# Performance work log

Measured on AMD Instinct MI355X. Metric: run time of the kernel, lower is better.

Reference implementation:

```python
"""Hybrid decoder layer with parallel head groups (Hymba-style integration).

One layer, causal at every position:
  h   = RMSNorm(x)
  P   = h @ W_in                         single combined projection, columns partitioned:
        [ pool channels (1024) | q (8x128) | k (8x128) | v (8x128) ]
  A   = multi-scale causal pooling mixer on the pool channels (4 groups, windows 2/4/8/16,
        trailing mean minus token, per-group linear map, per-channel scale)
  B   = dilated sliding-window attention, 8 heads, patterns (128,1),(512,4),(2048,16),
        keys gathered by stride, ALiBi penalty, branches merged by softmax denominators
  x   = x + concat(RMSNorm(A), RMSNorm(B)) @ W_out
  x   = x + relu(RMSNorm(x) @ W_up)^2 @ W_down
  out = RMSNorm(x)
Input x: (BATCH, SEQ, D_MODEL) float32. Output: (BATCH, SEQ, D_MODEL).
"""
import jax, jax.numpy as jnp
from jax import lax

D_MODEL = 2048
BATCH = 2
SEQ = 16384
DEPTH = 1

MIX_WIDTH = D_MODEL
POOL_WIDTH = MIX_WIDTH // 2
POOL_WINDOWS = (2, 4, 8, 16)
POOL_GROUP = POOL_WIDTH // len(POOL_WINDOWS)
ATTN_WIDTH = MIX_WIDTH - POOL_WIDTH
HEAD_DIM = 128
N_HEADS = ATTN_WIDTH // HEAD_DIM
DILATED_PATTERNS = ((128, 1), (512, 4), (2048, 16))
MAX_WINDOW = max(w for w, _ in DILATED_PATTERNS)
Q_BLOCK = 128
IN_WIDTH = POOL_WIDTH + 3 * ATTN_WIDTH
D_FF = 4 * D_MODEL
NORM_EPS = 1e-6


def rmsnorm(x, g):
    xf = x.astype(jnp.float32)
    y = xf * lax.rsqrt(jnp.mean(xf * xf, axis=-1, keepdims=True) + NORM_EPS)
    return (y * g.astype(jnp.float32)).astype(x.dtype)


def alibi_slopes():
    return 2.0 ** (-8.0 * jnp.arange(1, N_HEADS + 1, dtype=jnp.float32) / N_HEADS)


def pool_mixer(u, pool_w, pool_scale):
    B, S, _ = u.shape
    uf = u.astype(jnp.float32)
    cs = jnp.cumsum(uf, axis=1)
    pos = jnp.arange(1, S + 1, dtype=jnp.float32)[None, :, None]
    diffs = []
    for g, w in enumerate(POOL_WINDOWS):
        c = cs[..., g * POOL_GROUP:(g + 1) * POOL_GROUP]
        trailing = c - jnp.pad(c, ((0, 0), (w, 0), (0, 0)))[:, :S]
        mean = trailing / jnp.minimum(pos, float(w))
        diffs.append(mean - uf[..., g * POOL_GROUP:(g + 1) * POOL_GROUP])
    d = jnp.stack(diffs, axis=2).astype(u.dtype)
    y = jnp.einsum('bsgc,gcf->bsgf', d, pool_w).reshape(B, S, POOL_WIDTH)
    return y * pool_scale


def dilated_attention(q, k, v, slopes):
    B, S, H, Dh = q.shape
    scale = Dh ** -0.5
    kp = jnp.pad(k, ((0, 0), (MAX_WINDOW, 0), (0, 0), (0, 0)))
    vp = jnp.pad(v, ((0, 0), (MAX_WINDOW, 0), (0, 0), (0, 0)))
    qi = jnp.arange(Q_BLOCK)

    def block(b0):
        qb = lax.dynamic_slice_in_dim(q, b0, Q_BLOCK, axis=1).astype(jnp.float32) * scale
        kwin = lax.dynamic_slice_in_dim(kp, b0, Q_BLOCK + MAX_WINDOW, axis=1)
        vwin = lax.dynamic_slice_in_dim(vp, b0, Q_BLOCK + MAX_WINDOW, axis=1)
        ms, dens, nums = [], [], []
        for window, dil in DILATED_PATTERNS:
            dist = jnp.arange(window // dil + 1) * dil
            idx = qi[:, None] + MAX_WINDOW - dist[None, :]
            valid = (b0 + qi)[:, None] >= dist[None, :]
            kg = jnp.take(kwin, idx, axis=1).astype(jnp.float32)
            vg = jnp.take(vwin, idx, axis=1).astype(jnp.float32)
            s = jnp.einsum('bqhd,bqjhd->bqhj', qb, kg)
            s = s - slopes[:, None] * dist.astype(jnp.float32)[None, :]
            s = jnp.where(valid[None, :, None, :], s, -jnp.inf)
            m = jnp.max(s, axis=-1)
            p = jnp.exp(s - m[..., None])
            ms.append(m)
            dens.append(jnp.sum(p, axis=-1))
            nums.append(jnp.einsum('bqhj,bqjhd->bqhd', p, vg))
        m_all = jnp.stack(ms)
        w = jnp.exp(m_all - jnp.max(m_all, axis=0))
        den = jnp.sum(w * jnp.stack(dens), axis=0)
        num = jnp.sum(w[..., None] * jnp.stack(nums), axis=0)
        return num / den[..., None]

    starts = jnp.arange(S // Q_BLOCK) * Q_BLOCK
    out = lax.map(block, starts)
    return out.transpose(1, 0, 2, 3, 4).reshape(B, S, H * Dh).astype(q.dtype)


def setup_inputs(seed: int = 0) -> dict:
    key = jax.random.key(seed)
    ks = jax.random.split(key, 12)
    f32 = jnp.float32
    x = jax.random.normal(ks[0], (BATCH, SEQ, D_MODEL), f32)
    norm_mix_g = 1.0 + 0.05 * jax.random.normal(ks[1], (DEPTH, D_MODEL), f32)
    w_in = jax.random.normal(ks[2], (DEPTH, D_MODEL, IN_WIDTH), f32) * D_MODEL ** -0.5
    pool_w = jax.random.normal(ks[3], (DEPTH, len(POOL_WINDOWS), POOL_GROUP, POOL_GROUP), f32) * POOL_GROUP ** -0.5
    pool_scale = 1.0 + 0.1 * jax.random.normal(ks[4], (DEPTH, POOL_WIDTH), f32)
    pool_out_norm_g = 1.0 + 0.05 * jax.random.normal(ks[5], (DEPTH, POOL_WIDTH), f32)
    attn_out_norm_g = 1.0 + 0.05 * jax.random.normal(ks[6], (DEPTH, ATTN_WIDTH), f32)
    w_out = jax.random.normal(ks[7], (DEPTH, MIX_WIDTH, D_MODEL), f32) * MIX_WIDTH ** -0.5
    norm_mlp_g = 1.0 + 0.05 * jax.random.normal(ks[8], (DEPTH, D_MODEL), f32)
    w_up = jax.random.normal(ks[9], (DEPTH, D_MODEL, D_FF), f32) * D_MODEL ** -0.5
    w_down = jax.random.normal(ks[10], (DEPTH, D_FF, D_MODEL), f32) * D_FF ** -0.5
    norm_final_g = 1.0 + 0.05 * jax.random.normal(ks[11], (D_MODEL,), f32)
    return {"x": x, "norm_mix_g": norm_mix_g, "w_in": w_in, "pool_w": pool_w,
            "pool_scale": pool_scale, "pool_out_norm_g": pool_out_norm_g,
            "attn_out_norm_g": attn_out_norm_g, "w_out": w_out, "norm_mlp_g": norm_mlp_g,
            "w_up": w_up, "w_down": w_down, "norm_final_g": norm_final_g}


def reference(x, norm_mix_g, w_in, pool_w, pool_scale, pool_out_norm_g, attn_out_norm_g,
              w_out, norm_mlp_g, w_up, w_down, norm_final_g):
    B, S, _ = x.shape
    slopes = alibi_slopes()
    for l in range(DEPTH):
        h = rmsnorm(x, norm_mix_g[l])
        proj = h @ w_in[l]
        u = proj[..., :POOL_WIDTH]
        qkv = proj[..., POOL_WIDTH:].reshape(B, S, 3, N_HEADS, HEAD_DIM)
        y_pool = rmsnorm(pool_mixer(u, pool_w[l], pool_scale[l]), pool_out_norm_g[l])
        y_attn = rmsnorm(dilated_attention(qkv[:, :, 0], qkv[:, :, 1], qkv[:, :, 2], slopes),
                         attn_out_norm_g[l])
        x = x + jnp.concatenate([y_pool, y_attn], axis=-1) @ w_out[l]
        h = rmsnorm(x, norm_mlp_g[l])
        x = x + jnp.square(jax.nn.relu(h @ w_up[l])) @ w_down[l]
    return rmsnorm(x, norm_final_g)
```

## Files before the change

kernel.hip:

```cpp
#include <hip/hip_runtime.h>
#include <hip/hip_cooperative_groups.h>
#include <cstdio>
#include <cstdint>
#include <cmath>
namespace cg = cooperative_groups;
namespace pg8 {
#define PG8_LAS __attribute__((address_space(3)))
typedef unsigned short bf16_t;
typedef short bf16x8 __attribute__((ext_vector_type(8)));
typedef float f32x4 __attribute__((ext_vector_type(4)));
typedef unsigned u32x4 __attribute__((ext_vector_type(4)));
constexpr int BM = 256, BK = 64, HALF = 128, HTB = HALF * BK * 2  , STAGE_BYTES = 8 * HTB, NXCD = 8, WGM = 8;

__host__ __device__ __forceinline__ int lds_byte(int r, int c) { const int st = (r >> 4) * 2 + (c >> 5), rr = r & 15, cc = c & 31, ob = rr * 64 + cc * 2; return st * 1024 + (ob ^ (((ob >> 9) & 1) << 5)); }
__host__ __device__ __forceinline__ void stage_rc(int b, int& R, int& C) { const int st = b / 1024, sb = b % 1024, swz = sb ^ (((sb >> 9) & 1) << 5); R = (st >> 1) * 16 + swz / 64; C = (st & 1) * 32 + (swz % 64) / 2; }
__host__ __device__ __forceinline__ int perm32(int rho) { const int n = rho >> 4, i = rho & 15; return 8 * (i >> 2) + 4 * n + (i & 3); }

struct Unit { int pm, pn; };
struct Gemm { const bf16_t* A; const bf16_t* Bt; int M, N, K; };

struct StaticOrder {
    int nM, nN, nwg, G, c;
    __host__ __device__ void init(int M, int N, int G_, int c_) { nM = M / BM; nN = N / BM; nwg = nM * nN; G = G_; c = c_; }
    __host__ __device__ bool next(int i, Unit& u) const {
// ... 137 lines not shown
#pragma unroll
        for (int a = 0; a < 2; ++a)
#pragma unroll
            for (int b = 0; b < 2; ++b)
#pragma unroll
                for (int m = 0; m < 4; ++m)
#pragma unroll
                    for (int n = 0; n < 2; ++n) acc[a][b][m][n] = (f32x4){0.f, 0.f, 0.f, 0.f};
        cur = nxt; cA = nA; cB = nB; ++ui;
        if constexpr (ALIGN_EPI) { if (wr == 1) PG8_BAR; }
    }
    PG8_WAIT_V(0);
    if constexpr (!ALIGN_EPI) { if (wr == 0) PG8_BAR; }
    PG8_BAR;
    if constexpr (Epi::AFTER_DRAIN) { E.fused(acc, cur, wr, wc, fr, fq, lds, wid, lane); S.done(cur); }
#undef PG8_SA
#undef PG8_SB
#undef PG8_STAGE
#undef PG8_LDA
#undef PG8_LDB
#undef PG8_MMA
#undef PG8_WAIT_V
#undef PG8_WAIT_L
#undef PG8_BAR
#undef PG8_SCHED
}
}
#define PG8_SP2 true
#define PG8_ALIGN true

namespace pg8 {
template <int ACT  > struct EpiBf16Act {
    static constexpr bool PERM = true, AFTER_DRAIN = false;
    bf16_t* O; int ldc;
    __device__ __forceinline__ void operator()(const f32x4 (&acc)[2][2][4][2], const Unit& u, int wr, int wc, int fr, int fq) const {
        const int row0 = u.pm * BM + wr * 64 + fr; const int col0 = u.pn * BM + wc * 32 + 8 * fq;
#pragma unroll
        for (int ai = 0; ai < 2; ++ai)
#pragma unroll
            for (int m = 0; m < 4; ++m) { bf16_t* rowp = O + (size_t)(row0 + ai * HALF + m * 16) * ldc + col0;
#pragma unroll
                for (int bj = 0; bj < 2; ++bj) { f32x4 v0 = acc[ai][bj][m][0], v1 = acc[ai][bj][m][1];
                    if (ACT == 2) {
#pragma unroll
                        for (int e = 0; e < 4; ++e) { const float a = fmaxf(v0[e], 0.f), b = fmaxf(v1[e], 0.f); v0[e] = a * a; v1[e] = b * b; } }
                    u32x4 w; w.x = cvt_pk_bf16(v0[0], v0[1]); w.y = cvt_pk_bf16(v0[2], v0[3]); w.z = cvt_pk_bf16(v1[0], v1[1]); w.w = cvt_pk_bf16(v1[2], v1[3]);
                    *(u32x4*)(rowp + bj * HALF) = w; } }
    }
};
struct EpiResF32 {
    static constexpr bool PERM = false, AFTER_DRAIN = false;
    const float* base; float* out; int ldc;
    __device__ __forceinline__ void operator()(const f32x4 (&acc)[2][2][4][2], const Unit& u, int wr, int wc, int fr, int fq) const {
        const int col0 = u.pn * BM + wc * 32 + 4 * fq;
#pragma unroll
        for (int ai = 0; ai < 2; ++ai)
#pragma unroll
            for (int m = 0; m < 4; ++m) { const int r = ai * HALF + wr * 64 + m * 16 + fr; const size_t off = (size_t)(u.pm * BM + r) * ldc + col0;
#pragma unroll
                for (int bj = 0; bj < 2; ++bj)
#pragma unroll
                    for (int n = 0; n < 2; ++n) { const f32x4 bs = *(const f32x4*)(base + off + bj * HALF + n * 16); *(f32x4*)(out + off + bj * HALF + n * 16) = bs + acc[ai][bj][m][n]; } }
    }
};
}

namespace pg8 {
template <int REPN> struct RepOrder {
    StaticOrder b;
    __host__ __device__ void init(int M, int N, int G_, int c_) { b.init(M, N, G_, c_); }
    __host__ __device__ bool next(int i, Unit& u) const { return b.next(i / REPN, u); }
    __device__ __forceinline__ void a_ready(const Unit&) const {}
    __device__ __forceinline__ void done(const Unit&) const {}
};
}
constexpr int BATCH = 2, SEQ = 16384, DM = 2048, M = BATCH * SEQ;
constexpr int POOLW = 1024, ATTW = 1024, NHEAD = 8, HD = 128, INW = 4096, DFF = 8192;
constexpr int PP = INW + 136;
constexpr float EPS = 1e-6f;
constexpr float QSCALE = 0.08838834764831845f * 1.4426950408889634f;
constexpr float LOG2E = 1.4426950408889634f;
constexpr int NWAVES = 8, NTHREADS = 512;

constexpr size_t MiB = 1u << 20;
constexpr size_t WS_BAR = 16384;
constexpr size_t WS_WCAT = 2 * MiB;
constexpr size_t WS_WOUT = 18 * MiB;
constexpr size_t WS_WUP = 26 * MiB;
constexpr size_t WS_WDN = 58 * MiB;
constexpr size_t WS_XN = 96 * MiB;
constexpr size_t WS_PROJ = 224 * MiB;
constexpr size_t WS_CAT = 496 * MiB;
constexpr size_t WS_OPART = 624 * MiB;
constexpr size_t WS_ML = 816 * MiB;
constexpr size_t WS_H = 224 * MiB;
constexpr size_t WS_END = 822 * MiB;
static_assert(WS_PROJ + (size_t)M * PP * 2 <= WS_CAT, "proj fits");

constexpr int RING_BYTES = 131072;
constexpr int LDS_BYTES = 147456;

#define LAS __attribute__((address_space(3)))
typedef unsigned short bf16;
typedef unsigned v4u __attribute__((ext_vector_type(4)));
typedef unsigned v2u __attribute__((ext_vector_type(2)));
typedef float f32x4 __attribute__((ext_vector_type(4)));
typedef float f32x2 __attribute__((ext_vector_type(2)));
typedef float f32x16 __attribute__((ext_vector_type(16)));
typedef short bf16x8 __attribute__((ext_vector_type(8)));
typedef short s16x4 __attribute__((ext_vector_type(4)));

__device__ __forceinline__ unsigned f2bf(float f) { unsigned u = __builtin_bit_cast(unsigned, f); return (u + 0x7fffu + ((u >> 16) & 1u)) >> 16; }
__device__ __forceinline__ unsigned pk2(float lo, float hi) { return f2bf(lo) | (f2bf(hi) << 16); }
__device__ __forceinline__ float bflo(unsigned w) { return __builtin_bit_cast(float, w << 16); }
__device__ __forceinline__ float bfhi(unsigned w) { return __builtin_bit_cast(float, w & 0xffff0000u); }
__device__ __forceinline__ float wave_sum(float v) {
#pragma unroll
    for (int o = 1; o < 64; o <<= 1) v += __shfl_xor(v, o);
    return v;
}

__device__ __forceinline__ void p0_transpose_item(const float* W, int ldw, int K, int N, bf16* WT, int row_off, int nscale, float sc, LAS float* scr, int item, int lane) {
    const int nblk = N / 32, kb = item / nblk, nb = item % nblk, k0 = 64 * kb, n0 = 32 * nb;
    const float s = (n0 < nscale) ? sc : 1.0f;
    f32x4 wv[8];
#pragma unroll
    for (int i = 0; i < 8; ++i) wv[i] = *(const f32x4*)(W + (size_t)(k0 + 8 * i + (lane >> 3)) * ldw + n0 + 4 * (lane & 7));
#pragma unroll
    for (int i = 0; i < 8; ++i) { LAS float* d = scr + (8 * i + (lane >> 3)) * 33 + 4 * (lane & 7); d[0] = wv[i].x * s; d[1] = wv[i].y * s; d[2] = wv[i].z * s; d[3] = wv[i].w * s; }
    asm volatile("s_waitcnt lgkmcnt(0)" ::: "memory");
    const int c = lane & 7;
#pragma unroll
    for (int j = 0; j < 4; ++j) { const int n = (lane >> 3) + 8 * j; const LAS float* sp = scr + (8 * c) * 33 + n;
        v4u o; o.x = pk2(sp[0 * 33], sp[1 * 33]); o.y = pk2(sp[2 * 33], sp[3 * 33]); o.z = pk2(sp[4 * 33], sp[5 * 33]); o.w = pk2(sp[6 * 33], sp[7 * 33]);
        *(v4u*)(WT + (size_t)(row_off + n0 + n) * K + k0 + 8 * c) = o; }
    asm volatile("s_waitcnt lgkmcnt(0)" ::: "memory");
}
template <bool BF> __device__ __forceinline__ void rms_row(const float* xrow, const float* g, void* orow, int lane) {
    const f32x4* xr = (const f32x4*)xrow + lane; const f32x4* gr = (const f32x4*)g + lane;
    f32x4 v[8]; float s = 0.f;
#pragma unroll
    for (int j = 0; j < 8; ++j) { v[j] = xr[64 * j]; s += (v[j].x * v[j].x + v[j].y * v[j].y) + (v[j].z * v[j].z + v[j].w * v[j].w); }
    const float rstd = 1.0f / sqrtf(wave_sum(s) * (1.0f / DM) + EPS);
#pragma unroll
    for (int j = 0; j < 8; ++j) { const f32x4 gg = gr[64 * j]; const f32x4 o = v[j] * rstd * gg;
        if (BF) { v2u w; w.x = pk2(o.x, o.y); w.y = pk2(o.z, o.w); ((v2u*)orow)[64 * j + lane] = w; }
        else ((f32x4*)orow)[64 * j + lane] = o; }
}

constexpr int TILE_B = 8192;
constexpr int WAVE_LDS = 2 * TILE_B;
__device__ __forceinline__ int crow(int r, int hi) { return (r & 3) + 8 * (r >> 2) + 4 * hi; }
__device__ __forceinline__ int swz16(int row) { return ((row & 3) << 2) | ((row >> 2) & 3); }
__device__ __forceinline__ s16x4 vtr(const LAS char* p) { typedef short v4i16_t __attribute__((ext_vector_type(4))); return __builtin_bit_cast(s16x4, __builtin_amdgcn_ds_read_tr16_b64_v4i16((LAS v4i16_t*)p)); }
__device__ __forceinline__ unsigned cvtpk(float lo, float hi) { unsigned r; asm("v_cvt_pk_bf16_f32 %0, %1, %2" : "=v"(r) : "v"(lo), "v"(hi)); return r; }

constexpr int ATT_P = 3, ATT_R = 4, ATT_STEPS = 36, SLOT_B = 2 * TILE_B, OST_OFF = ATT_R * SLOT_B;
__device__ __forceinline__ void attn_wg_unit(const bf16* __restrict__ proj, bf16* __restrict__ opart, f32x2* __restrict__ ml, int wgu, LAS char* lds, int wave, int lane, const int pv) {
    const int p = wgu >> 8, rem = wgu & 255, bh = rem >> 4, b = bh >> 3, h = bh & 7, blk0 = (rem & 15) * 32;
    const int ls = 2 * p, r = blk0 >> (9 - ls), ib0 = blk0 & ((512 >> ls) - 1);
    const int q = lane & 31, hi = lane >> 5;
    const size_t rowbase = (size_t)b * SEQ + r;
    const float sl = __builtin_amdgcn_exp2f(-(float)(h + 1)) * LOG2E * (float)(1 << ls);
    const float b4 = sl * (float)(4 * hi);
    LAS char* ost = lds + OST_OFF + wave * TILE_B;
    const int lr = lane >> 4, c0 = (lane & 15) ^ (lr << 2);
    const int swzq = swz16(q);
    const int kb = q * 256 + 16 * (hi ^ swzq);
    const int qq = (lane & 15) >> 2, pp = lane & 3, bk = (lane >> 4) & 1;
    const int vb = TILE_B + (4 * hi + qq) * 256 + 8 * (pp & 1) + 16 * ((2 * bk + (pp >> 1)) ^ hi ^ (qq << 2));
    const int ob = q * 256 + 8 * hi + 16 * swzq;
    const size_t rstep = ((size_t)PP * 2) << ls;
    const char* KVu = (const char*)(proj + rowbase * PP + POOLW + ATTW + h * HD) + (size_t)(4 * wave) * rstep;
    const unsigned voff = (unsigned)((((size_t)lr << ls) * PP + (c0 ^ (wave & 3)) * 8) * 2);
    const int kbmax = (512 >> ls) - 1;
#define ATT_DMA(t_) do { int kbi_ = ib0 - 4 + (t_); kbi_ = kbi_ < 0 ? 0 : (kbi_ > kbmax ? kbmax : kbi_); if (pv == 3) kbi_ = 0; const char* ub_ = KVu + (size_t)(kbi_ * 32) * rstep + voff; \
        LAS char* sl_ = lds + ((t_) & (ATT_R - 1)) * SLOT_B + wave * 1024; \
        __builtin_amdgcn_global_load_lds((const unsigned*)ub_, (LAS unsigned*)sl_, 16, 0, 0); \
        __builtin_amdgcn_global_load_lds((const unsigned*)(ub_ + ATTW * 2), (LAS unsigned*)(sl_ + TILE_B), 16, 0, 0); } while (0)
    const char* Qu = (const char*)(proj + rowbase * PP + POOLW + h * HD);
    unsigned voffq[4];
#pragma unroll
    for (int x = 0; x < 4; ++x) voffq[x] = (unsigned)((((size_t)lr << ls) * PP + (c0 ^ x) * 8) * 2);
#define ATT_QDMA(j_) do { const char* uq_ = Qu + (size_t)((ib0 + (j_)) * 32) * rstep; _Pragma("unroll") for (int jj_ = 0; jj_ < 8; ++jj_) \
        __builtin_amdgcn_global_load_lds((const unsigned*)(uq_ + (size_t)(4 * jj_) * rstep + voffq[jj_ & 3]), (LAS unsigned*)(ost + jj_ * 1024), 16, 0, 0); } while (0)
    asm volatile("s_waitcnt lgkmcnt(0)" ::: "memory");
    __builtin_amdgcn_s_barrier();
    asm volatile("" ::: "memory");
    int jcur = wave;
    ATT_QDMA(jcur);
    ATT_DMA(0); ATT_DMA(1); ATT_DMA(2);
    bf16x8 qf[8];
#pragma unroll
    for (int s = 0; s < 8; ++s) qf[s] = (bf16x8){0, 0, 0, 0, 0, 0, 0, 0};
    float m = -1e30f, l = 0.f;
    f32x16 o[4];
#pragma unroll
    for (int c = 0; c < 4; ++c)
#pragma unroll
        for (int e = 0; e < 16; ++e) o[c][e] = 0.f;
    for (int t = 0; t < ATT_STEPS; ++t) {
        asm volatile("s_waitcnt vmcnt(4)" ::: "memory");
        __builtin_amdgcn_s_barrier();
        asm volatile("" ::: "memory");
        ATT_DMA(t + ATT_P);
        const int kt = t - jcur;
        if (kt >= 0 && kt <= 4) {
            if (ib0 - 4 + t >= 0 && pv != 4) {
                const LAS char* slot = lds + (t & (ATT_R - 1)) * SLOT_B;
                if (kt == 0 || t == 4 - ib0) {
#pragma unroll
                    for (int ss = 0; ss < 8; ++ss) qf[ss] = *(const LAS bf16x8*)(ost + (kb ^ (32 * ss)));
                }
                bf16x8 kf[8];
#pragma unroll
                for (int ss = 0; ss < 8; ++ss) kf[ss] = *(const LAS bf16x8*)(slot + (kb ^ (32 * ss)));
                f32x16 s;
#pragma unroll
                for (int e = 0; e < 16; ++e) s[e] = 0.f;
#pragma unroll
                for (int ss = 0; ss < 8; ++ss) s = __builtin_amdgcn_mfma_f32_32x32x16_bf16(kf[ss], qf[ss], s, 0, 0, 0);
                const int dbase = q + 128 - 32 * kt;
                float mx = -INFINITY;
                if (kt == 0 || kt == 4) {
#pragma unroll
                    for (int e = 0; e < 16; ++e) { const int dl = dbase - crow(e, hi); float v = __builtin_fmaf(sl, (float)((e & 3) + 8 * (e >> 2)), s[e]); v = (dl < 0 || dl > 128) ? -INFINITY : v; s[e] = v; mx = fmaxf(mx, v); }
                } else {
#pragma unroll
                    for (int e = 0; e < 16; ++e) { const float v = __builtin_fmaf(sl, (float)((e & 3) + 8 * (e >> 2)), s[e]); s[e] = v; mx = fmaxf(mx, v); }
                }
                mx += b4;
                mx = fmaxf(mx, __shfl_xor(mx, 32));
                const float sd = sl * (float)dbase;
                const float mn = fmaxf(m, mx - sd), alpha = __builtin_amdgcn_exp2f(m - mn);
                m = mn;
                const float sh = mn + sd - b4;
                float ps = 0.f;
#pragma unroll
                for (int e = 0; e < 16; ++e) { s[e] = __builtin_amdgcn_exp2f(s[e] - sh); ps += s[e]; }
                l = l * alpha + ps;
#pragma unroll
                for (int c = 0; c < 4; ++c)
#pragma unroll
                    for (int e = 0; e < 16; ++e) o[c][e] *= alpha;
                v4u pw0, pw1;
                pw0.x = cvtpk(s[0], s[1]); pw0.y = cvtpk(s[2], s[3]); pw0.z = cvtpk(s[4], s[5]); pw0.w = cvtpk(s[6], s[7]);
                pw1.x = cvtpk(s[8], s[9]); pw1.y = cvtpk(s[10], s[11]); pw1.z = cvtpk(s[12], s[13]); pw1.w = cvtpk(s[14], s[15]);
                const bf16x8 pf0 = __builtin_bit_cast(bf16x8, pw0), pf1 = __builtin_bit_cast(bf16x8, pw1);
#pragma unroll
                for (int ch = 0; ch < 2; ++ch) {
                    s16x4 vr[2][4];
#pragma unroll
                    for (int c2 = 0; c2 < 2; ++c2)
#pragma unroll
                        for (int kk = 0; kk < 4; ++kk) vr[c2][kk] = vtr(slot + ((vb ^ (16 * ((4 * (2 * ch + c2)) ^ (2 * (kk & 1))))) + 2048 * kk));
#pragma unroll
                    for (int c2 = 0; c2 < 2; ++c2) { const int c = 2 * ch + c2;
                        const bf16x8 vf0 = (bf16x8){vr[c2][0][0], vr[c2][0][1], vr[c2][0][2], vr[c2][0][3], vr[c2][1][0], vr[c2][1][1], vr[c2][1][2], vr[c2][1][3]};
                        const bf16x8 vf1 = (bf16x8){vr[c2][2][0], vr[c2][2][1], vr[c2][2][2], vr[c2][2][3], vr[c2][3][0], vr[c2][3][1], vr[c2][3][2], vr[c2][3][3]};
                        o[c] = __builtin_amdgcn_mfma_f32_32x32x16_bf16(vf0, pf0, o[c], 0, 0, 0);
                        o[c] = __builtin_amdgcn_mfma_f32_32x32x16_bf16(vf1, pf1, o[c], 0, 0, 0); }
                }
                asm volatile("s_waitcnt lgkmcnt(0)" ::: "memory");
            }
            if (kt == 4) {
                const float lt = l + __shfl_xor(l, 32), inv = 1.0f / lt;
                const size_t qrow = rowbase + ((size_t)((ib0 + jcur) * 32 + q) << ls);
#pragma unroll
                for (int c = 0; c < 4; ++c)
#pragma unroll
                    for (int g4 = 0; g4 < 4; ++g4) { v2u w; w.x = cvtpk(o[c][4 * g4] * inv, o[c][4 * g4 + 1] * inv); w.y = cvtpk(o[c][4 * g4 + 2] * inv, o[c][4 * g4 + 3] * inv);
                        *(LAS v2u*)(ost + (ob ^ (16 * (4 * c + g4)))) = w; }
                asm volatile("s_waitcnt lgkmcnt(0)" ::: "memory");
                bf16* Ob = opart + ((size_t)p * M + rowbase) * ATTW + h * HD;
                if (pv == 0)
#pragma unroll
                for (int j = 0; j < 8; ++j) { const v4u w = *(const LAS v4u*)(ost + j * 1024 + lane * 16);
                    *(v4u*)(Ob + ((size_t)((ib0 + jcur) * 32 + 4 * j + lr) << ls) * ATTW + (c0 ^ (j & 3)) * 8) = w; }
                if (hi == 0 && pv == 0) ml[((size_t)p * M + qrow) * NHEAD + h] = (f32x2){m, lt};
                asm volatile("s_waitcnt lgkmcnt(0)" ::: "memory");
                jcur += 8;
                if (jcur < 32) ATT_QDMA(jcur);
                m = -1e30f; l = 0.f;
#pragma unroll
                for (int c = 0; c < 4; ++c)
#pragma unroll
                    for (int e = 0; e < 16; ++e) o[c][e] = 0.f;
            }
        }
    }
#undef ATT_DMA
#undef ATT_QDMA
}

__device__ __forceinline__ void merge_row(const bf16* __restrict__ proj, const bf16* __restrict__ opart, const f32x2* __restrict__ ml, const float* __restrict__ gp, const float* __restrict__ ga,
                                          bf16* __restrict__ cat, int row, int lane) {
    const int t = row & (SEQ - 1), c0 = lane * 16;
    float y[16];
    {
        const int w = 2 << (lane >> 4), cnt = (t + 1 < w) ? t + 1 : w;
        float acc[16];
#pragma unroll
        for (int j = 0; j < 16; ++j) acc[j] = 0.f;
#pragma unroll
        for (int hb = 0; hb < 2; ++hb) {
            v4u za[8], zb[8];
#pragma unroll
            for (int i = 0; i < 8; ++i) { const int ii = 8 * hb + i; const v4u* zp = (const v4u*)(proj + (size_t)(row - (ii < cnt ? ii : 0)) * PP + c0); za[i] = zp[0]; zb[i] = zp[1]; }
#pragma unroll
            for (int i = 0; i < 8; ++i) {
                const int ii = 8 * hb + i; const v4u a = za[i], b = zb[i]; const float mk = (ii == 0) ? -(float)(cnt - 1) : ((ii < cnt) ? 1.0f : 0.0f);
                float f[16] = {bflo(a.x), bfhi(a.x), bflo(a.y), bfhi(a.y), bflo(a.z), bfhi(a.z), bflo(a.w), bfhi(a.w), bflo(b.x), bfhi(b.x), bflo(b.y), bfhi(b.y), bflo(b.z), bfhi(b.z), bflo(b.w), bfhi(b.w)};
#pragma unroll
                for (int j = 0; j < 16; ++j) acc[j] += mk * f[j];
            }
        }
        const float ic = 1.0f / (float)cnt;
#pragma unroll
        for (int j = 0; j < 16; ++j) y[j] = acc[j] * ic;
    }
    {
        float ss = 0.f;
#pragma unroll
// ... 108 lines not shown

#ifndef MK_N_LAUNCHES
#define MK_N_LAUNCHES 1
#endif
constexpr int N_PHASES = 9;
#ifndef PROBE_SYNC
#define PROBE_SYNC 0
#endif
#ifndef PROBE_GEMM
#define PROBE_GEMM -1
#endif
#ifndef PROBE_VAR
#define PROBE_VAR 0
#endif
#ifndef PROBE_REP
#define PROBE_REP -1
#endif
#define REP(k) for (int rep_ = 0; rep_ < ((PROBE_REP) == (k) ? 2 : 1); ++rep_)
struct Args { const float* in[12]; float* out; unsigned char* ws; int ph_lo, ph_hi; };

__global__ void __launch_bounds__(NTHREADS, 2) fwd_mega(Args args) {
    extern __shared__ __attribute__((aligned(16))) unsigned char lds_raw[];
    LAS unsigned char* lds = (LAS unsigned char*)lds_raw;
    const int tid = threadIdx.x, lane = tid & 63, wave = __builtin_amdgcn_readfirstlane(tid >> 6);
    const int G = gridDim.x, bx = blockIdx.x;
    const int gw = bx * NWAVES + wave, NGW = G * NWAVES;
    unsigned char* ws = args.ws;
    const float* x = args.in[0]; const float* g_mix = args.in[1]; const float* w_in = args.in[2]; const float* pool_w = args.in[3]; const float* pool_scale = args.in[4];
    const float* g_pool = args.in[5]; const float* g_attn = args.in[6]; const float* w_out = args.in[7]; const float* g_mlp = args.in[8]; const float* w_up = args.in[9];
    const float* w_down = args.in[10]; const float* g_fin = args.in[11];
    float* out = args.out;
    bf16* WCAT = (bf16*)(ws + WS_WCAT); bf16* WOUT = (bf16*)(ws + WS_WOUT); bf16* WUP = (bf16*)(ws + WS_WUP); bf16* WDN = (bf16*)(ws + WS_WDN);
    bf16* XN = (bf16*)(ws + WS_XN); bf16* PROJ = (bf16*)(ws + WS_PROJ); bf16* CAT = (bf16*)(ws + WS_CAT); bf16* OPART = (bf16*)(ws + WS_OPART);
    f32x2* ML = (f32x2*)(ws + WS_ML); bf16* HB = (bf16*)(ws + WS_H);
    const int lo = args.ph_lo, hi = args.ph_hi;
#define IN(k) (lo <= (k) && (k) < hi)
#define SEAM(k) do { if (IN(k) && IN((k) + 1)) { if ((k) == 0) { cg::this_grid().sync(); xbar = xcd_barrier_post((unsigned*)(ws + WS_BAR), (volatile LAS unsigned*)(lds + RING_BYTES + 320)); } else xcd_barrier(xbar); } } while (0)
    XcdBarrier xbar; xbar.bar = (unsigned*)(ws + WS_BAR); xbar.x = 0; xbar.st = (volatile LAS unsigned*)(lds + RING_BYTES + 320);
    if (lo == 0 && hi == N_PHASES) {
        if (bx == 0) for (int i = tid; i < XCD_BAR_WORDS; i += NTHREADS) __hip_atomic_store((unsigned*)(ws + WS_BAR) + i, 0u, __ATOMIC_RELAXED, __HIP_MEMORY_SCOPE_AGENT);
        if (tid < 2) ((volatile LAS unsigned*)(lds + RING_BYTES + 320))[tid] = 0u;
        __syncthreads();
    }

    if (IN(0)) REP(0) {
        const int pv0 = rep_ == 0 ? 0 : PROBE_VAR;
        if (pv0 == 0 || pv0 == 1)
        {
            LAS float* wt = (LAS float*)lds;
            const int f = tid & 255, kh = tid >> 8;
            for (int tile = bx; tile < 512; tile += G) {
                const int g = tile >> 7, k0 = (tile & 127) * 16;
#pragma unroll
                for (int j = 0; j < 8; ++j) { const int idx = tid + 512 * j, kk = idx >> 8, c = idx & 255; wt[kk * 256 + c] = w_in[(size_t)(k0 + kk) * INW + g * 256 + c]; }
                __syncthreads();
                float acc[8];
#pragma unroll
                for (int kk = 0; kk < 8; ++kk) acc[kk] = 0.f;
                const float* pw = pool_w + (size_t)g * 65536 + f;
                for (int cb = 0; cb < 256; cb += 32) {
                    float pv_[32];
#pragma unroll
                    for (int i = 0; i < 32; ++i) pv_[i] = pw[(cb + i) * 256];
#pragma unroll
                    for (int i = 0; i < 32; i += 4)
#pragma unroll
                        for (int kk = 0; kk < 8; ++kk) { const f32x4 v = *(const LAS f32x4*)(wt + (8 * kh + kk) * 256 + cb + i); acc[kk] += (pv_[i] * v.x + pv_[i + 1] * v.y) + (pv_[i + 2] * v.z + pv_[i + 3] * v.w); }
                }
                const float sc = pool_scale[g * 256 + f];
                v4u o; o.x = pk2(acc[0] * sc, acc[1] * sc); o.y = pk2(acc[2] * sc, acc[3] * sc); o.z = pk2(acc[4] * sc, acc[5] * sc); o.w = pk2(acc[6] * sc, acc[7] * sc);
                *(v4u*)(WCAT + (size_t)(g * 256 + f) * DM + k0 + 8 * kh) = o;
                __syncthreads();
            }
        }
        if (pv0 == 0 || pv0 == 2)
        {
            LAS float* scr = (LAS float*)(lds + wave * 16384);
            constexpr int I_QKV = (DM / 64) * (3 * ATTW / 32), I_O = (DM / 64) * (DM / 32), I_U = (DM / 64) * (DFF / 32), I_D = (DFF / 64) * (DM / 32);
            for (int it = gw; it < I_QKV + I_O + I_U + I_D; it += NGW) {
                int r = it;
                if (r < I_QKV) { p0_transpose_item(w_in + POOLW, INW, DM, 3 * ATTW, WCAT, POOLW, ATTW, QSCALE, scr, r, lane); continue; } r -= I_QKV;
                if (r < I_O) { p0_transpose_item(w_out, DM, DM, DM, WOUT, 0, 0, 1.f, scr, r, lane); continue; } r -= I_O;
                if (r < I_U) { p0_transpose_item(w_up, DFF, DM, DFF, WUP, 0, 0, 1.f, scr, r, lane); continue; } r -= I_U;
                p0_transpose_item(w_down, DM, DFF, DM, WDN, 0, 0, 1.f, scr, r, lane);
            }
        }
        if (pv0 == 0 || pv0 == 3)
        for (int m = gw; m < M; m += NGW) rms_row<true>(x + (size_t)m * DM, g_mix, XN + (size_t)m * DM, lane);
    }
    SEAM(0);
    for (int xs_ = 0; xs_ < PROBE_SYNC; ++xs_) cg::this_grid().sync();
    if (IN(1)) REP(1) {
        __syncthreads();
        pg8::Gemm g{XN, WCAT, M, INW, DM}; pg8::RepOrder<(PROBE_GEMM == 1 ? 2 : 1)> S; S.init(M, INW, G, bx);
        pg8::EpiBf16Act<0> E{PROJ, PP};
        pg8::gemm_phase<pg8::EpiBf16Act<0>, pg8::RepOrder<(PROBE_GEMM == 1 ? 2 : 1)>, PG8_ALIGN, PG8_SP2>(lds, g, S, E);
    }
    SEAM(1);
    if (IN(2)) REP(2) {
        for (int u = bx; u < 768; u += G) attn_wg_unit(PROJ, OPART, ML, u, (LAS char*)lds, wave, lane, rep_ == 0 ? 0 : PROBE_VAR);
        asm volatile("s_waitcnt vmcnt(0)" ::: "memory");
        __syncthreads();
    }
    SEAM(2);
    if (IN(3)) REP(3) {
        for (int m = gw; m < M; m += NGW) merge_row(PROJ, OPART, ML, g_pool, g_attn, CAT, m, lane);
    }
    SEAM(3);
    if (IN(4)) REP(4) {
        __syncthreads();
        pg8::Gemm g{CAT, WOUT, M, DM, DM}; pg8::RepOrder<(PROBE_GEMM == 4 ? 2 : 1)> S; S.init(M, DM, G, bx);
        pg8::EpiResF32 E{x, out, DM};
        pg8::gemm_phase<pg8::EpiResF32, pg8::RepOrder<(PROBE_GEMM == 4 ? 2 : 1)>, PG8_ALIGN, PG8_SP2>(lds, g, S, E);
    }
    SEAM(4);
    if (IN(5)) REP(5) {
        for (int m = gw; m < M; m += NGW) rms_row<true>(out + (size_t)m * DM, g_mlp, XN + (size_t)m * DM, lane);
    }
    SEAM(5);
    if (IN(6)) REP(6) {
        __syncthreads();
        pg8::Gemm g{XN, WUP, M, DFF, DM}; pg8::RepOrder<(PROBE_GEMM == 6 ? 2 : 1)> S; S.init(M, DFF, G, bx);
        pg8::EpiBf16Act<2> E{HB, DFF};
        pg8::gemm_phase<pg8::EpiBf16Act<2>, pg8::RepOrder<(PROBE_GEMM == 6 ? 2 : 1)>, PG8_ALIGN, PG8_SP2>(lds, g, S, E);
    }
    SEAM(6);
    if (IN(7)) REP(7) {
        __syncthreads();
        pg8::Gemm g{HB, WDN, M, DM, DFF}; pg8::StaticOrder S; S.init(M, DM, G, bx);
        pg8::EpiResF32 E{out, out, DM};
        pg8::gemm_phase<pg8::EpiResF32, pg8::StaticOrder, PG8_ALIGN, PG8_SP2>(lds, g, S, E);
    }
    SEAM(7);
    if (IN(8)) REP(8) {
        for (int m = gw; m < M; m += NGW) rms_row<false>(out + (size_t)m * DM, g_fin, out + (size_t)m * DM, lane);
    }
#undef IN
#undef SEAM
}

extern "C" void kernel_launch(void* const* d_in, const int* in_sizes, int n_in, void* d_out, int out_size, void* d_ws, size_t ws_size, hipStream_t stream) {
    static int grid = 0;
    if (grid == 0) {
        if (n_in != 12 || in_sizes[0] != M * DM || out_size != M * DM || ws_size < WS_END) { fprintf(stderr, "kernel_launch: unexpected shapes (n_in %d, in0 %d, out %d, ws %zu); nothing launched\n", n_in, n_in > 0 ? in_sizes[0] : -1, out_size, ws_size); grid = -1; return; }
        int dev = 0, cus = 0, per_cu = 0;
        if (hipGetDevice(&dev) != hipSuccess || hipDeviceGetAttribute(&cus, hipDeviceAttributeMultiprocessorCount, dev) != hipSuccess) { fprintf(stderr, "kernel_launch: device query failed\n"); grid = -1; return; }
        if (hipFuncSetAttribute((const void*)fwd_mega, hipFuncAttributeMaxDynamicSharedMemorySize, LDS_BYTES) != hipSuccess) { fprintf(stderr, "kernel_launch: hipFuncSetAttribute failed\n"); grid = -1; return; }
        if (hipOccupancyMaxActiveBlocksPerMultiprocessor(&per_cu, (const void*)fwd_mega, NTHREADS, LDS_BYTES) != hipSuccess || per_cu < 1) { fprintf(stderr, "kernel_launch: occupancy query gave %d\n", per_cu); per_cu = 1; }
        (void)hipGetLastError();
        grid = cus * per_cu;
    }
    if (grid < 0) return;
    Args a{};
    for (int i = 0; i < 12; ++i) a.in[i] = (const float*)d_in[i];
    a.out = (float*)d_out; a.ws = (unsigned char*)d_ws;
#if MK_N_LAUNCHES == 1
    a.ph_lo = 0; a.ph_hi = N_PHASES;
    void* kargs[] = {&a};
    hipError_t e = hipLaunchCooperativeKernel((const void*)fwd_mega, dim3(grid), dim3(NTHREADS), kargs, LDS_BYTES, stream);
    if (e != hipSuccess) fprintf(stderr, "kernel_launch: cooperative launch failed: %s (grid %d)\n", hipGetErrorString(e), grid);
#else
    for (int ph = 0; ph < N_PHASES; ++ph) {
        a.ph_lo = ph; a.ph_hi = ph + 1;
        hipLaunchKernelGGL(fwd_mega, dim3(grid), dim3(NTHREADS), LDS_BYTES, stream, a);
    }
#endif
}
```

Measured before the change: 3.200 ms.

## Fuse MLP RMSNorm into GEMM epilogues, store residual as bf16, restructure attention loop

The residual epilogues now write the residual stream as bf16 and accumulate per-row sums of squares with atomics. That removes the separate MLP RMSNorm pass: the norm gain is folded into W_up, and the row scale is applied after relu-square (1/ms, which equals rstd squared). The final RMSNorm reads the bf16 residual and the precomputed sum of squares. The attention inner loop is also reworked: Q is read from LDS per step instead of held in registers, V loads are split around the softmax, permlane32_swap replaces the shuffle, the max rescale is skipped unless the max grows by more than 8, and finalization moves into its own step. Storing the residual in bf16 lowers precision, and the atomics make row sums depend on accumulation order.

```diff
diff --git a/kernel.hip b/kernel.hip
--- a/kernel.hip
+++ b/kernel.hip
@@ -193,35 +193,44 @@
 namespace pg8 {
 template <int ACT  > struct EpiBf16Act {
     static constexpr bool PERM = true, AFTER_DRAIN = false;
-    bf16_t* O; int ldc;
+    bf16_t* O; int ldc; const float* ssq; float inv_n, eps;
     __device__ __forceinline__ void operator()(const f32x4 (&acc)[2][2][4][2], const Unit& u, int wr, int wc, int fr, int fq) const {
         const int row0 = u.pm * BM + wr * 64 + fr; const int col0 = u.pn * BM + wc * 32 + 8 * fq;
 #pragma unroll
         for (int ai = 0; ai < 2; ++ai)
 #pragma unroll
             for (int m = 0; m < 4; ++m) { bf16_t* rowp = O + (size_t)(row0 + ai * HALF + m * 16) * ldc + col0;
+                const float r2 = (ACT == 2 && ssq) ? 1.0f / (ssq[row0 + ai * HALF + m * 16] * inv_n + eps) : 1.0f;
 #pragma unroll
                 for (int bj = 0; bj < 2; ++bj) { f32x4 v0 = acc[ai][bj][m][0], v1 = acc[ai][bj][m][1];
                     if (ACT == 2) {
 #pragma unroll
-                        for (int e = 0; e < 4; ++e) { const float a = fmaxf(v0[e], 0.f), b = fmaxf(v1[e], 0.f); v0[e] = a * a; v1[e] = b * b; } }
+                        for (int e = 0; e < 4; ++e) { const float a = fmaxf(v0[e], 0.f), b = fmaxf(v1[e], 0.f); v0[e] = a * a * r2; v1[e] = b * b * r2; } }
                     u32x4 w; w.x = cvt_pk_bf16(v0[0], v0[1]); w.y = cvt_pk_bf16(v0[2], v0[3]); w.z = cvt_pk_bf16(v1[0], v1[1]); w.w = cvt_pk_bf16(v1[2], v1[3]);
                     *(u32x4*)(rowp + bj * HALF) = w; } }
     }
 };
-struct EpiResF32 {
-    static constexpr bool PERM = false, AFTER_DRAIN = false;
-    const float* base; float* out; int ldc;
+template <bool BASE_BF16> struct EpiResBf16 {
+    static constexpr bool PERM = true, AFTER_DRAIN = false;
+    const void* base; bf16_t* xb; int ldc; float* ssq;
     __device__ __forceinline__ void operator()(const f32x4 (&acc)[2][2][4][2], const Unit& u, int wr, int wc, int fr, int fq) const {
-        const int col0 = u.pn * BM + wc * 32 + 4 * fq;
+        const int row0 = u.pm * BM + wr * 64 + fr; const int col0 = u.pn * BM + wc * 32 + 8 * fq;
 #pragma unroll
         for (int ai = 0; ai < 2; ++ai)
 #pragma unroll
-            for (int m = 0; m < 4; ++m) { const int r = ai * HALF + wr * 64 + m * 16 + fr; const size_t off = (size_t)(u.pm * BM + r) * ldc + col0;
-#pragma unroll
-                for (int bj = 0; bj < 2; ++bj)
-#pragma unroll
-                    for (int n = 0; n < 2; ++n) { const f32x4 bs = *(const f32x4*)(base + off + bj * HALF + n * 16); *(f32x4*)(out + off + bj * HALF + n * 16) = bs + acc[ai][bj][m][n]; } }
+            for (int m = 0; m < 4; ++m) { const int row = row0 + ai * HALF + m * 16; const size_t off = (size_t)row * ldc + col0; float sq = 0.f;
+#pragma unroll
+                for (int bj = 0; bj < 2; ++bj) {
+                    f32x4 b0, b1;
+                    if (BASE_BF16) { const u32x4 w = *(const u32x4*)((const bf16_t*)base + off + bj * HALF);
+                        b0 = (f32x4){__builtin_bit_cast(float, w.x << 16), __builtin_bit_cast(float, w.x & 0xffff0000u), __builtin_bit_cast(float, w.y << 16), __builtin_bit_cast(float, w.y & 0xffff0000u)};
+                        b1 = (f32x4){__builtin_bit_cast(float, w.z << 16), __builtin_bit_cast(float, w.z & 0xffff0000u), __builtin_bit_cast(float, w.w << 16), __builtin_bit_cast(float, w.w & 0xffff0000u)}; }
+                    else { b0 = *(const f32x4*)((const float*)base + off + bj * HALF); b1 = *(const f32x4*)((const float*)base + off + bj * HALF + 4); }
+                    const f32x4 v0 = b0 + acc[ai][bj][m][0], v1 = b1 + acc[ai][bj][m][1];
+                    sq += (v0[0] * v0[0] + v0[1] * v0[1]) + (v0[2] * v0[2] + v0[3] * v0[3]) + (v1[0] * v1[0] + v1[1] * v1[1]) + (v1[2] * v1[2] + v1[3] * v1[3]);
+                    u32x4 w; w.x = cvt_pk_bf16(v0[0], v0[1]); w.y = cvt_pk_bf16(v0[2], v0[3]); w.z = cvt_pk_bf16(v1[0], v1[1]); w.w = cvt_pk_bf16(v1[2], v1[3]);
+                    *(u32x4*)(xb + off + bj * HALF) = w; }
+                sq += __shfl_xor(sq, 16); sq += __shfl_xor(sq, 32); if (fq == 0) atomicAdd(ssq + row, sq); }
     }
 };
 }
@@ -245,6 +254,7 @@
 
 constexpr size_t MiB = 1u << 20;
 constexpr size_t WS_BAR = 16384;
+constexpr size_t WS_SSQ = 1 * MiB;
 constexpr size_t WS_WCAT = 2 * MiB;
 constexpr size_t WS_WOUT = 18 * MiB;
 constexpr size_t WS_WUP = 26 * MiB;
@@ -281,14 +291,14 @@
     return v;
 }
 
-__device__ __forceinline__ void p0_transpose_item(const float* W, int ldw, int K, int N, bf16* WT, int row_off, int nscale, float sc, LAS float* scr, int item, int lane) {
+__device__ __forceinline__ void p0_transpose_item(const float* W, int ldw, int K, int N, bf16* WT, int row_off, int nscale, float sc, const float* kscale, LAS float* scr, int item, int lane) {
     const int nblk = N / 32, kb = item / nblk, nb = item % nblk, k0 = 64 * kb, n0 = 32 * nb;
     const float s = (n0 < nscale) ? sc : 1.0f;
     f32x4 wv[8];
 #pragma unroll
     for (int i = 0; i < 8; ++i) wv[i] = *(const f32x4*)(W + (size_t)(k0 + 8 * i + (lane >> 3)) * ldw + n0 + 4 * (lane & 7));
 #pragma unroll
-    for (int i = 0; i < 8; ++i) { LAS float* d = scr + (8 * i + (lane >> 3)) * 33 + 4 * (lane & 7); d[0] = wv[i].x * s; d[1] = wv[i].y * s; d[2] = wv[i].z * s; d[3] = wv[i].w * s; }
+    for (int i = 0; i < 8; ++i) { const float sk = kscale ? s * kscale[k0 + 8 * i + (lane >> 3)] : s; LAS float* d = scr + (8 * i + (lane >> 3)) * 33 + 4 * (lane & 7); d[0] = wv[i].x * sk; d[1] = wv[i].y * sk; d[2] = wv[i].z * sk; d[3] = wv[i].w * sk; }
     asm volatile("s_waitcnt lgkmcnt(0)" ::: "memory");
     const int c = lane & 7;
 #pragma unroll
@@ -351,105 +361,94 @@
     int jcur = wave;
     ATT_QDMA(jcur);
     ATT_DMA(0); ATT_DMA(1); ATT_DMA(2);
-    bf16x8 qf[8];
-#pragma unroll
-    for (int s = 0; s < 8; ++s) qf[s] = (bf16x8){0, 0, 0, 0, 0, 0, 0, 0};
     float m = -1e30f, l = 0.f;
     f32x16 o[4];
 #pragma unroll
     for (int c = 0; c < 4; ++c)
 #pragma unroll
         for (int e = 0; e < 16; ++e) o[c][e] = 0.f;
+#define ATT_FINALIZE() do { \
+        float lt_; { auto rr_ = __builtin_amdgcn_permlane32_swap(__float_as_uint(l), __float_as_uint(l), false, false); lt_ = __uint_as_float(rr_[0]) + __uint_as_float(rr_[1]); } \
+        const float inv_ = 1.0f / lt_; const size_t qrow_ = rowbase + ((size_t)((ib0 + jcur) * 32 + q) << ls); \
+        _Pragma("unroll") for (int c = 0; c < 4; ++c) _Pragma("unroll") for (int g4 = 0; g4 < 4; ++g4) { v2u w_; w_.x = cvtpk(o[c][4 * g4] * inv_, o[c][4 * g4 + 1] * inv_); w_.y = cvtpk(o[c][4 * g4 + 2] * inv_, o[c][4 * g4 + 3] * inv_); \
+            *(LAS v2u*)(ost + (ob ^ (16 * (4 * c + g4)))) = w_; } \
+        asm volatile("s_waitcnt lgkmcnt(0)" ::: "memory"); \
+        bf16* Ob_ = opart + ((size_t)p * M + rowbase) * ATTW + h * HD; \
+        if (pv == 0) { _Pragma("unroll") for (int j = 0; j < 8; ++j) { const v4u w_ = *(const LAS v4u*)(ost + j * 1024 + lane * 16); \
+            *(v4u*)(Ob_ + ((size_t)((ib0 + jcur) * 32 + 4 * j + lr) << ls) * ATTW + (c0 ^ (j & 3)) * 8) = w_; } \
+            if (hi == 0) ml[((size_t)p * M + qrow_) * NHEAD + h] = (f32x2){m, lt_}; } \
+        asm volatile("s_waitcnt lgkmcnt(0)" ::: "memory"); \
+        m = -1e30f; l = 0.f; \
+        _Pragma("unroll") for (int c = 0; c < 4; ++c) _Pragma("unroll") for (int e = 0; e < 16; ++e) o[c][e] = 0.f; } while (0)
     for (int t = 0; t < ATT_STEPS; ++t) {
         asm volatile("s_waitcnt vmcnt(4)" ::: "memory");
         __builtin_amdgcn_s_barrier();
         asm volatile("" ::: "memory");
         ATT_DMA(t + ATT_P);
         const int kt = t - jcur;
-        if (kt >= 0 && kt <= 4) {
-            if (ib0 - 4 + t >= 0 && pv != 4) {
-                const LAS char* slot = lds + (t & (ATT_R - 1)) * SLOT_B;
-                if (kt == 0 || t == 4 - ib0) {
-#pragma unroll
-                    for (int ss = 0; ss < 8; ++ss) qf[ss] = *(const LAS bf16x8*)(ost + (kb ^ (32 * ss)));
-                }
-                bf16x8 kf[8];
-#pragma unroll
-                for (int ss = 0; ss < 8; ++ss) kf[ss] = *(const LAS bf16x8*)(slot + (kb ^ (32 * ss)));
-                f32x16 s;
-#pragma unroll
-                for (int e = 0; e < 16; ++e) s[e] = 0.f;
-#pragma unroll
-                for (int ss = 0; ss < 8; ++ss) s = __builtin_amdgcn_mfma_f32_32x32x16_bf16(kf[ss], qf[ss], s, 0, 0, 0);
-                const int dbase = q + 128 - 32 * kt;
-                float mx = -INFINITY;
-                if (kt == 0 || kt == 4) {
-#pragma unroll
-                    for (int e = 0; e < 16; ++e) { const int dl = dbase - crow(e, hi); float v = __builtin_fmaf(sl, (float)((e & 3) + 8 * (e >> 2)), s[e]); v = (dl < 0 || dl > 128) ? -INFINITY : v; s[e] = v; mx = fmaxf(mx, v); }
-                } else {
-#pragma unroll
-                    for (int e = 0; e < 16; ++e) { const float v = __builtin_fmaf(sl, (float)((e & 3) + 8 * (e >> 2)), s[e]); s[e] = v; mx = fmaxf(mx, v); }
-                }
-                mx += b4;
-                mx = fmaxf(mx, __shfl_xor(mx, 32));
-                const float sd = sl * (float)dbase;
-                const float mn = fmaxf(m, mx - sd), alpha = __builtin_amdgcn_exp2f(m - mn);
-                m = mn;
-                const float sh = mn + sd - b4;
-                float ps = 0.f;
-#pragma unroll
-                for (int e = 0; e < 16; ++e) { s[e] = __builtin_amdgcn_exp2f(s[e] - sh); ps += s[e]; }
-                l = l * alpha + ps;
+        if (kt == 5) {
+            ATT_FINALIZE();
+            jcur += 8;
+            if (jcur < 32) ATT_QDMA(jcur);
+        } else if (kt >= 0 && kt <= 4 && ib0 - 4 + t >= 0 && pv != 4) {
+            const LAS char* slot = lds + (t & (ATT_R - 1)) * SLOT_B;
+            f32x16 s;
+#pragma unroll
+            for (int e = 0; e < 16; ++e) s[e] = 0.f;
+#pragma unroll
+            for (int ss = 0; ss < 8; ++ss) {
+                const bf16x8 kf = *(const LAS bf16x8*)(slot + (kb ^ (32 * ss))), qv = *(const LAS bf16x8*)(ost + (kb ^ (32 * ss)));
+                s = __builtin_amdgcn_mfma_f32_32x32x16_bf16(kf, qv, s, 0, 0, 0); }
+            s16x4 vr[4][4];
+#pragma unroll
+            for (int c = 0; c < 2; ++c)
+#pragma unroll
+                for (int kk = 0; kk < 4; ++kk) vr[c][kk] = vtr(slot + ((vb ^ (16 * ((4 * c) ^ (2 * (kk & 1))))) + 2048 * kk));
+            const int dbase = q + 128 - 32 * kt;
+            float mx = -INFINITY;
+            if (kt == 0 || kt == 4) {
+#pragma unroll
+                for (int e = 0; e < 16; ++e) { const int dl = dbase - crow(e, hi); float v = __builtin_fmaf(sl, (float)((e & 3) + 8 * (e >> 2)), s[e]); v = (dl < 0 || dl > 128) ? -INFINITY : v; s[e] = v; mx = fmaxf(mx, v); }
+            } else {
+#pragma unroll
+                for (int e = 0; e < 16; ++e) { const float v = __builtin_fmaf(sl, (float)((e & 3) + 8 * (e >> 2)), s[e]); s[e] = v; mx = fmaxf(mx, v); }
+            }
+            mx += b4;
+            { auto rr = __builtin_amdgcn_permlane32_swap(__float_as_uint(mx), __float_as_uint(mx), false, false); mx = fmaxf(__uint_as_float(rr[0]), __uint_as_float(rr[1])); }
+            const float sd = sl * (float)dbase;
+            const float mc = mx - sd;
+            if (__any(mc > m + 8.0f)) {
+                const float mn = fmaxf(m, mc), alpha = __builtin_amdgcn_exp2f(m - mn);
+                m = mn; l *= alpha;
 #pragma unroll
                 for (int c = 0; c < 4; ++c)
 #pragma unroll
                     for (int e = 0; e < 16; ++e) o[c][e] *= alpha;
-                v4u pw0, pw1;
-                pw0.x = cvtpk(s[0], s[1]); pw0.y = cvtpk(s[2], s[3]); pw0.z = cvtpk(s[4], s[5]); pw0.w = cvtpk(s[6], s[7]);
-                pw1.x = cvtpk(s[8], s[9]); pw1.y = cvtpk(s[10], s[11]); pw1.z = cvtpk(s[12], s[13]); pw1.w = cvtpk(s[14], s[15]);
-                const bf16x8 pf0 = __builtin_bit_cast(bf16x8, pw0), pf1 = __builtin_bit_cast(bf16x8, pw1);
-#pragma unroll
-                for (int ch = 0; ch < 2; ++ch) {
-                    s16x4 vr[2][4];
-#pragma unroll
-                    for (int c2 = 0; c2 < 2; ++c2)
-#pragma unroll
-                        for (int kk = 0; kk < 4; ++kk) vr[c2][kk] = vtr(slot + ((vb ^ (16 * ((4 * (2 * ch + c2)) ^ (2 * (kk & 1))))) + 2048 * kk));
-#pragma unroll
-                    for (int c2 = 0; c2 < 2; ++c2) { const int c = 2 * ch + c2;
-                        const bf16x8 vf0 = (bf16x8){vr[c2][0][0], vr[c2][0][1], vr[c2][0][2], vr[c2][0][3], vr[c2][1][0], vr[c2][1][1], vr[c2][1][2], vr[c2][1][3]};
-                        const bf16x8 vf1 = (bf16x8){vr[c2][2][0], vr[c2][2][1], vr[c2][2][2], vr[c2][2][3], vr[c2][3][0], vr[c2][3][1], vr[c2][3][2], vr[c2][3][3]};
-                        o[c] = __builtin_amdgcn_mfma_f32_32x32x16_bf16(vf0, pf0, o[c], 0, 0, 0);
-                        o[c] = __builtin_amdgcn_mfma_f32_32x32x16_bf16(vf1, pf1, o[c], 0, 0, 0); }
-                }
-                asm volatile("s_waitcnt lgkmcnt(0)" ::: "memory");
             }
-            if (kt == 4) {
-                const float lt = l + __shfl_xor(l, 32), inv = 1.0f / lt;
-                const size_t qrow = rowbase + ((size_t)((ib0 + jcur) * 32 + q) << ls);
-#pragma unroll
-                for (int c = 0; c < 4; ++c)
-#pragma unroll
-                    for (int g4 = 0; g4 < 4; ++g4) { v2u w; w.x = cvtpk(o[c][4 * g4] * inv, o[c][4 * g4 + 1] * inv); w.y = cvtpk(o[c][4 * g4 + 2] * inv, o[c][4 * g4 + 3] * inv);
-                        *(LAS v2u*)(ost + (ob ^ (16 * (4 * c + g4)))) = w; }
-                asm volatile("s_waitcnt lgkmcnt(0)" ::: "memory");
-                bf16* Ob = opart + ((size_t)p * M + rowbase) * ATTW + h * HD;
-                if (pv == 0)
-#pragma unroll
-                for (int j = 0; j < 8; ++j) { const v4u w = *(const LAS v4u*)(ost + j * 1024 + lane * 16);
-                    *(v4u*)(Ob + ((size_t)((ib0 + jcur) * 32 + 4 * j + lr) << ls) * ATTW + (c0 ^ (j & 3)) * 8) = w; }
-                if (hi == 0 && pv == 0) ml[((size_t)p * M + qrow) * NHEAD + h] = (f32x2){m, lt};
-                asm volatile("s_waitcnt lgkmcnt(0)" ::: "memory");
-                jcur += 8;
-                if (jcur < 32) ATT_QDMA(jcur);
-                m = -1e30f; l = 0.f;
-#pragma unroll
-                for (int c = 0; c < 4; ++c)
-#pragma unroll
-                    for (int e = 0; e < 16; ++e) o[c][e] = 0.f;
-            }
+            const float sh = m + sd - b4;
+            float ps = 0.f;
+#pragma unroll
+            for (int e = 0; e < 16; ++e) { s[e] = __builtin_amdgcn_exp2f(s[e] - sh); ps += s[e]; }
+            l += ps;
+            v4u pw0, pw1;
+            pw0.x = cvtpk(s[0], s[1]); pw0.y = cvtpk(s[2], s[3]); pw0.z = cvtpk(s[4], s[5]); pw0.w = cvtpk(s[6], s[7]);
+            pw1.x = cvtpk(s[8], s[9]); pw1.y = cvtpk(s[10], s[11]); pw1.z = cvtpk(s[12], s[13]); pw1.w = cvtpk(s[14], s[15]);
+            const bf16x8 pf0 = __builtin_bit_cast(bf16x8, pw0), pf1 = __builtin_bit_cast(bf16x8, pw1);
+#pragma unroll
+            for (int c = 2; c < 4; ++c)
+#pragma unroll
+                for (int kk = 0; kk < 4; ++kk) vr[c][kk] = vtr(slot + ((vb ^ (16 * ((4 * c) ^ (2 * (kk & 1))))) + 2048 * kk));
+#pragma unroll
+            for (int c = 0; c < 4; ++c) {
+                const bf16x8 vf0 = (bf16x8){vr[c][0][0], vr[c][0][1], vr[c][0][2], vr[c][0][3], vr[c][1][0], vr[c][1][1], vr[c][1][2], vr[c][1][3]};
+                const bf16x8 vf1 = (bf16x8){vr[c][2][0], vr[c][2][1], vr[c][2][2], vr[c][2][3], vr[c][3][0], vr[c][3][1], vr[c][3][2], vr[c][3][3]};
+                o[c] = __builtin_amdgcn_mfma_f32_32x32x16_bf16(vf0, pf0, o[c], 0, 0, 0);
+                o[c] = __builtin_amdgcn_mfma_f32_32x32x16_bf16(vf1, pf1, o[c], 0, 0, 0); }
+            asm volatile("s_waitcnt lgkmcnt(0)" ::: "memory");
         }
     }
+    if (jcur < 32) ATT_FINALIZE();
+#undef ATT_FINALIZE
 #undef ATT_DMA
 #undef ATT_QDMA
 }
@@ -624,7 +623,7 @@
     float* out = args.out;
     bf16* WCAT = (bf16*)(ws + WS_WCAT); bf16* WOUT = (bf16*)(ws + WS_WOUT); bf16* WUP = (bf16*)(ws + WS_WUP); bf16* WDN = (bf16*)(ws + WS_WDN);
     bf16* XN = (bf16*)(ws + WS_XN); bf16* PROJ = (bf16*)(ws + WS_PROJ); bf16* CAT = (bf16*)(ws + WS_CAT); bf16* OPART = (bf16*)(ws + WS_OPART);
-    f32x2* ML = (f32x2*)(ws + WS_ML); bf16* HB = (bf16*)(ws + WS_H);
+    f32x2* ML = (f32x2*)(ws + WS_ML); bf16* HB = (bf16*)(ws + WS_H); float* SSQ = (float*)(ws + WS_SSQ);
     const int lo = args.ph_lo, hi = args.ph_hi;
 #define IN(k) (lo <= (k) && (k) < hi)
 #define SEAM(k) do { if (IN(k) && IN((k) + 1)) { if ((k) == 0) { cg::this_grid().sync(); xbar = xcd_barrier_post((unsigned*)(ws + WS_BAR), (volatile LAS unsigned*)(lds + RING_BYTES + 320)); } else xcd_barrier(xbar); } } while (0)
@@ -637,6 +636,7 @@
 
     if (IN(0)) REP(0) {
         const int pv0 = rep_ == 0 ? 0 : PROBE_VAR;
+        for (int i = bx * NTHREADS + tid; i < 2 * M; i += G * NTHREADS) SSQ[i] = 0.f;
         if (pv0 == 0 || pv0 == 1)
         {
             LAS float* wt = (LAS float*)lds;
@@ -671,10 +671,10 @@
             constexpr int I_QKV = (DM / 64) * (3 * ATTW / 32), I_O = (DM / 64) * (DM / 32), I_U = (DM / 64) * (DFF / 32), I_D = (DFF / 64) * (DM / 32);
             for (int it = gw; it < I_QKV + I_O + I_U + I_D; it += NGW) {
                 int r = it;
-                if (r < I_QKV) { p0_transpose_item(w_in + POOLW, INW, DM, 3 * ATTW, WCAT, POOLW, ATTW, QSCALE, scr, r, lane); continue; } r -= I_QKV;
-                if (r < I_O) { p0_transpose_item(w_out, DM, DM, DM, WOUT, 0, 0, 1.f, scr, r, lane); continue; } r -= I_O;
-                if (r < I_U) { p0_transpose_item(w_up, DFF, DM, DFF, WUP, 0, 0, 1.f, scr, r, lane); continue; } r -= I_U;
-                p0_transpose_item(w_down, DM, DFF, DM, WDN, 0, 0, 1.f, scr, r, lane);
+                if (r < I_QKV) { p0_transpose_item(w_in + POOLW, INW, DM, 3 * ATTW, WCAT, POOLW, ATTW, QSCALE, nullptr, scr, r, lane); continue; } r -= I_QKV;
+                if (r < I_O) { p0_transpose_item(w_out, DM, DM, DM, WOUT, 0, 0, 1.f, nullptr, scr, r, lane); continue; } r -= I_O;
+                if (r < I_U) { p0_transpose_item(w_up, DFF, DM, DFF, WUP, 0, 0, 1.f, g_mlp, scr, r, lane); continue; } r -= I_U;
+                p0_transpose_item(w_down, DM, DFF, DM, WDN, 0, 0, 1.f, nullptr, scr, r, lane);
             }
         }
         if (pv0 == 0 || pv0 == 3)
@@ -685,7 +685,7 @@
     if (IN(1)) REP(1) {
         __syncthreads();
         pg8::Gemm g{XN, WCAT, M, INW, DM}; pg8::RepOrder<(PROBE_GEMM == 1 ? 2 : 1)> S; S.init(M, INW, G, bx);
-        pg8::EpiBf16Act<0> E{PROJ, PP};
+        pg8::EpiBf16Act<0> E{PROJ, PP, nullptr, 0.f, 0.f};
         pg8::gemm_phase<pg8::EpiBf16Act<0>, pg8::RepOrder<(PROBE_GEMM == 1 ? 2 : 1)>, PG8_ALIGN, PG8_SP2>(lds, g, S, E);
     }
     SEAM(1);
@@ -702,30 +702,36 @@
     if (IN(4)) REP(4) {
         __syncthreads();
         pg8::Gemm g{CAT, WOUT, M, DM, DM}; pg8::RepOrder<(PROBE_GEMM == 4 ? 2 : 1)> S; S.init(M, DM, G, bx);
-        pg8::EpiResF32 E{x, out, DM};
-        pg8::gemm_phase<pg8::EpiResF32, pg8::RepOrder<(PROBE_GEMM == 4 ? 2 : 1)>, PG8_ALIGN, PG8_SP2>(lds, g, S, E);
+        pg8::EpiResBf16<false> E{x, XN, DM, SSQ};
+        pg8::gemm_phase<pg8::EpiResBf16<false>, pg8::RepOrder<(PROBE_GEMM == 4 ? 2 : 1)>, PG8_ALIGN, PG8_SP2>(lds, g, S, E);
     }
     SEAM(4);
-    if (IN(5)) REP(5) {
-        for (int m = gw; m < M; m += NGW) rms_row<true>(out + (size_t)m * DM, g_mlp, XN + (size_t)m * DM, lane);
-    }
-    SEAM(5);
     if (IN(6)) REP(6) {
         __syncthreads();
         pg8::Gemm g{XN, WUP, M, DFF, DM}; pg8::RepOrder<(PROBE_GEMM == 6 ? 2 : 1)> S; S.init(M, DFF, G, bx);
-        pg8::EpiBf16Act<2> E{HB, DFF};
+        pg8::EpiBf16Act<2> E{HB, DFF, SSQ, 1.0f / DM, EPS};
         pg8::gemm_phase<pg8::EpiBf16Act<2>, pg8::RepOrder<(PROBE_GEMM == 6 ? 2 : 1)>, PG8_ALIGN, PG8_SP2>(lds, g, S, E);
     }
     SEAM(6);
     if (IN(7)) REP(7) {
         __syncthreads();
         pg8::Gemm g{HB, WDN, M, DM, DFF}; pg8::StaticOrder S; S.init(M, DM, G, bx);
-        pg8::EpiResF32 E{out, out, DM};
-        pg8::gemm_phase<pg8::EpiResF32, pg8::StaticOrder, PG8_ALIGN, PG8_SP2>(lds, g, S, E);
+        pg8::EpiResBf16<true> E{XN, XN, DM, SSQ + M};
+        pg8::gemm_phase<pg8::EpiResBf16<true>, pg8::StaticOrder, PG8_ALIGN, PG8_SP2>(lds, g, S, E);
     }
     SEAM(7);
     if (IN(8)) REP(8) {
-        for (int m = gw; m < M; m += NGW) rms_row<false>(out + (size_t)m * DM, g_fin, out + (size_t)m * DM, lane);
+        for (int m = gw; m < M; m += NGW) {
+            const float rstd = 1.0f / sqrtf(SSQ[M + m] * (1.0f / DM) + EPS);
+            const v4u* xr = (const v4u*)(XN + (size_t)m * DM) + lane; const f32x4* gr = (const f32x4*)g_fin + 2 * lane; f32x4* orow = (f32x4*)(out + (size_t)m * DM) + 2 * lane;
+            v4u w[4];
+#pragma unroll
+            for (int j = 0; j < 4; ++j) w[j] = xr[64 * j];
+#pragma unroll
+            for (int j = 0; j < 4; ++j) { const f32x4 g0 = gr[128 * j], g1 = gr[128 * j + 1];
+                orow[128 * j] = (f32x4){bflo(w[j].x) * rstd * g0.x, bfhi(w[j].x) * rstd * g0.y, bflo(w[j].y) * rstd * g0.z, bfhi(w[j].y) * rstd * g0.w};
+                orow[128 * j + 1] = (f32x4){bflo(w[j].z) * rstd * g1.x, bfhi(w[j].z) * rstd * g1.y, bflo(w[j].w) * rstd * g1.z, bfhi(w[j].w) * rstd * g1.w}; }
+        }
     }
 #undef IN
 #undef SEAM
```

Result: faster. 3.013 ms (-5.8%).
